# Kernel optimization log

Measured on AMD Instinct MI355X. Metric: run time of the kernel, lower is better.

Reference implementation:

```python
"""One inference step (2 interleaved layers) of a chunk-causal hybrid streaming encoder.

Layer i uses token mixer (i mod 2): layer 0 = stick-breaking attention (no positional
encoding, strictly causal per frame), layer 1 = differential attention with ALiBi and a
block-causal chunk mask (CHUNK = 64). Every layer: pre-RMSNorm -> token mixer -> residual,
pre-RMSNorm -> squared-ReLU MLP (4*D) -> residual. One final RMSNorm.

Inputs:
  x_prompt (BATCH, SEQ, D_MODEL)          first SEQ frames of BATCH new streams (positions 0..SEQ-1)
  x_sample (DEC_BATCH, DEC_SEQ, D_MODEL)  next DEC_SEQ frames of DEC_BATCH running streams
                                          (positions PAST_LEN..PAST_LEN+DEC_SEQ-1)
  cache_k, cache_v (DEPTH, DEC_BATCH, PAST_LEN, D_MODEL)  per-layer K / V rows of the PAST_LEN cached
                                          frames, head-partitioned by that layer's mixer
  weights: norm_attn (DEPTH,D), w_qkv (DEPTH,D,3D), w_o (DEPTH,D,D), lambda_q1/k1/q2/k2
           (DEPTH//2, DIFF_QK_DIM), subln_g (DEPTH//2, DIFF_V_DIM), norm_mlp (DEPTH,D),
           w_up (DEPTH,D,4D), w_down (DEPTH,4D,D), norm_final (D,)
Returns the tuple
  (y_prompt    (BATCH, SEQ, D_MODEL),
   y_sample    (DEC_BATCH, DEC_SEQ, D_MODEL),
   new_k_prompt (DEPTH, BATCH, SEQ, D_MODEL),  new_v_prompt (DEPTH, BATCH, SEQ, D_MODEL),
   new_k_sample (DEPTH, DEC_BATCH, DEC_SEQ, D_MODEL), new_v_sample (DEPTH, DEC_BATCH, DEC_SEQ, D_MODEL))
"""
import math
import jax, jax.numpy as jnp
from jax import lax
import numpy as np

D_MODEL = 2048
BATCH = 4
SEQ = 8192
DEPTH = 2
DEC_BATCH = 8
DEC_SEQ = 16
PAST_LEN = 2048

CHUNK = 64
Q_BLOCK = 128
N_MIXERS = 2
SB_HEADS = 16
SB_HEAD_DIM = D_MODEL // SB_HEADS
DIFF_HEADS = 8
DIFF_QK_DIM = D_MODEL // (2 * DIFF_HEADS)
DIFF_V_DIM = 2 * DIFF_QK_DIM
D_FF = 4 * D_MODEL
N_DIFF_LAYERS = DEPTH // N_MIXERS
NORM_EPS = 1e-6
SUBLN_EPS = 1e-5


def rmsnorm(x, g, eps=NORM_EPS):
    xf = x.astype(jnp.float32)
    y = xf * lax.rsqrt(jnp.mean(xf * xf, axis=-1, keepdims=True) + eps)
    return (y * g.astype(jnp.float32)).astype(x.dtype)


def alibi_slopes(n):
    return jnp.asarray(np.array([2.0 ** (-8.0 * (i + 1) / n) for i in range(n)], dtype=np.float32))


def diff_lambda_init(layer_idx):
    return 0.8 - 0.6 * math.exp(-0.3 * layer_idx)


def stick_breaking_attn(q, k, v, q_pos, k_pos):
    z = jnp.einsum("bqhd,bkhd->bhqk", q.astype(jnp.float32), k.astype(jnp.float32)) * (SB_HEAD_DIM ** -0.5)
    allowed = k_pos[None, :] < q_pos[:, None]
    log_fail = jnp.where(allowed, jax.nn.log_sigmoid(-z), 0.0)
    suffix = lax.cumsum(log_fail, axis=3, reverse=True) - log_fail
    w = jnp.where(allowed, jnp.exp(jax.nn.log_sigmoid(z) + suffix), 0.0)
    out = jnp.einsum("bhqk,bkhd->bqhd", w, v.astype(jnp.float32))
    return out.astype(q.dtype)


def diff_attn(q, k, v, q_pos, k_pos, lam, subln_g, lambda_init):
    B, Tq = q.shape[:2]
    Tk = k.shape[1]
    s = jnp.einsum("bqhd,bkhd->bhqk", q.astype(jnp.float32), k.astype(jnp.float32)) * (DIFF_QK_DIM ** -0.5)
    slopes = jnp.repeat(alibi_slopes(DIFF_HEADS), 2)
    dist = jnp.abs(q_pos[:, None] - k_pos[None, :]).astype(jnp.float32)
    allowed = (k_pos[None, :] // CHUNK) <= (q_pos[:, None] // CHUNK)
    s = jnp.where(allowed, s - slopes[:, None, None] * dist, -jnp.inf)
    p = jax.nn.softmax(s, axis=-1).reshape(B, DIFF_HEADS, 2, Tq, Tk)
    w = p[:, :, 0] - lam * p[:, :, 1]
    o = jnp.einsum("bhqk,bkhd->bqhd", w, v.astype(jnp.float32))
    o = rmsnorm(o, subln_g, SUBLN_EPS) * (1.0 - lambda_init)
    return o.astype(q.dtype)


def sweep_query_blocks(attn_fn, q, q_pos):
    B, T = q.shape[:2]
    if T <= Q_BLOCK:
        return attn_fn(q, q_pos)
    nb = T // Q_BLOCK
    qb = jnp.moveaxis(q.reshape(B, nb, Q_BLOCK, *q.shape[2:]), 1, 0)
    pb = q_pos.reshape(nb, Q_BLOCK)
    ob = lax.map(lambda a: attn_fn(a[0], a[1]), (qb, pb))
    ob = jnp.moveaxis(ob, 0, 1)
    return ob.reshape(B, T, *ob.shape[3:])


def trunk_layer(i, x, past_k, past_v, q_pos, k_pos, g_attn, w_qkv_i, w_o_i,
                lq1, lk1, lq2, lk2, subln_g, g_mlp, w_up_i, w_down_i):
    B, T, _ = x.shape
    h = rmsnorm(x, g_attn)
    q, k, v = jnp.split(h @ w_qkv_i, 3, axis=-1)
    k_all = k if past_k is None else jnp.concatenate([past_k.astype(k.dtype), k], axis=1)
    v_all = v if past_v is None else jnp.concatenate([past_v.astype(v.dtype), v], axis=1)
    Tk = k_all.shape[1]
    if i % N_MIXERS == 0:
        qh = q.reshape(B, T, SB_HEADS, SB_HEAD_DIM)
        kh = k_all.reshape(B, Tk, SB_HEADS, SB_HEAD_DIM)
        vh = v_all.reshape(B, Tk, SB_HEADS, SB_HEAD_DIM)
        fn = lambda qb, pb: stick_breaking_attn(qb, kh, vh, pb, k_pos)
    else:
        j = i // N_MIXERS
        lam = (jnp.exp(jnp.sum(lq1[j].astype(jnp.float32) * lk1[j].astype(jnp.float32)))
               - jnp.exp(jnp.sum(lq2[j].astype(jnp.float32) * lk2[j].astype(jnp.float32)))
               + diff_lambda_init(i))
        qh = q.reshape(B, T, 2 * DIFF_HEADS, DIFF_QK_DIM)
        kh = k_all.reshape(B, Tk, 2 * DIFF_HEADS, DIFF_QK_DIM)
        vh = v_all.reshape(B, Tk, DIFF_HEADS, DIFF_V_DIM)
        g_sub = subln_g[j]
        li = diff_lambda_init(i)
        fn = lambda qb, pb: diff_attn(qb, kh, vh, pb, k_pos, lam, g_sub, li)
    mix = sweep_query_blocks(fn, qh, q_pos).reshape(B, T, D_MODEL)
    x = x + mix @ w_o_i
    h2 = rmsnorm(x, g_mlp)
    x = x + jnp.square(jax.nn.relu(h2 @ w_up_i)) @ w_down_i
    return x, k, v


def setup_inputs(seed: int = 0) -> dict:
    key = jax.random.key(seed)
    ks = jax.random.split(key, 16)
    f32 = jnp.float32
    nd = max(N_DIFF_LAYERS, 1) if DEPTH > 1 else N_DIFF_LAYERS
    return {
        "x_prompt": jax.random.normal(ks[0], (BATCH, SEQ, D_MODEL), f32),
        "x_sample": jax.random.normal(ks[1], (DEC_BATCH, DEC_SEQ, D_MODEL), f32),
        "cache_k": jax.random.normal(ks[2], (DEPTH, DEC_BATCH, PAST_LEN, D_MODEL), f32),
        "cache_v": jax.random.normal(ks[3], (DEPTH, DEC_BATCH, PAST_LEN, D_MODEL), f32),
        "norm_attn": 1.0 + 0.01 * jax.random.normal(ks[4], (DEPTH, D_MODEL), f32),
        "w_qkv": jax.random.normal(ks[5], (DEPTH, D_MODEL, 3 * D_MODEL), f32) * D_MODEL ** -0.5,
        "w_o": jax.random.normal(ks[6], (DEPTH, D_MODEL, D_MODEL), f32) * D_MODEL ** -0.5,
        "lambda_q1": 0.1 * jax.random.normal(ks[7], (nd, DIFF_QK_DIM), f32),
        "lambda_k1": 0.1 * jax.random.normal(ks[8], (nd, DIFF_QK_DIM), f32),
        "lambda_q2": 0.1 * jax.random.normal(ks[9], (nd, DIFF_QK_DIM), f32),
        "lambda_k2": 0.1 * jax.random.normal(ks[10], (nd, DIFF_QK_DIM), f32),
        "subln_g": 1.0 + 0.01 * jax.random.normal(ks[11], (nd, DIFF_V_DIM), f32),
        "norm_mlp": 1.0 + 0.01 * jax.random.normal(ks[12], (DEPTH, D_MODEL), f32),
        "w_up": jax.random.normal(ks[13], (DEPTH, D_MODEL, D_FF), f32) * D_MODEL ** -0.5,
        "w_down": jax.random.normal(ks[14], (DEPTH, D_FF, D_MODEL), f32) * D_FF ** -0.5,
        "norm_final": 1.0 + 0.01 * jax.random.normal(ks[15], (D_MODEL,), f32),
    }


def reference(x_prompt, x_sample, cache_k, cache_v, norm_attn, w_qkv, w_o,
              lambda_q1, lambda_k1, lambda_q2, lambda_k2, subln_g,
              norm_mlp, w_up, w_down, norm_final):
    t_p = x_prompt.shape[1]
    t_s = x_sample.shape[1]
    past = cache_k.shape[2]
    pos_p = jnp.arange(t_p, dtype=jnp.int32)
    pos_s = past + jnp.arange(t_s, dtype=jnp.int32)
    pos_s_keys = jnp.arange(past + t_s, dtype=jnp.int32)
    xp, xs = x_prompt, x_sample
    kp, vp, ksm, vsm = [], [], [], []
    for i in range(DEPTH):
        shared = (norm_attn[i], w_qkv[i], w_o[i], lambda_q1, lambda_k1, lambda_q2, lambda_k2,
                  subln_g, norm_mlp[i], w_up[i], w_down[i])
        xp, k_new, v_new = trunk_layer(i, xp, None, None, pos_p, pos_p, *shared)
        xs, k_s, v_s = trunk_layer(i, xs, cache_k[i], cache_v[i], pos_s, pos_s_keys, *shared)
        kp.append(k_new); vp.append(v_new); ksm.append(k_s); vsm.append(v_s)
    y_prompt = rmsnorm(xp, norm_final)
    y_sample = rmsnorm(xs, norm_final)
    return (y_prompt, y_sample, jnp.stack(kp), jnp.stack(vp), jnp.stack(ksm), jnp.stack(vsm))
```

## Files before the change

kernel.hip:

```cpp
#include <hip/hip_runtime.h>
#include <cstdio>
#include <cstdint>
constexpr int D = 2048, BATCH = 4, SEQ = 8192, DEC_B = 8, DEC_T = 16, PAST = 2048, FF = 8192;
constexpr int MP = BATCH * SEQ;
constexpr int MS = DEC_B * DEC_T;
constexpr int MV = MP + MS;
constexpr int M = 33024;
constexpr size_t QKV_WS_Q = (size_t)451 << 20, QKV_WS_STRIDE = (size_t)129 << 20;
constexpr size_t QKV_OUT_KP = (size_t)MV * D, QKV_OUT_VP = QKV_OUT_KP + 2 * (size_t)MP * D, QKV_OUT_KS = QKV_OUT_VP + 2 * (size_t)MP * D, QKV_OUT_VS = QKV_OUT_KS + 2 * (size_t)MS * D;
namespace pg8 {
#define PG8_LAS __attribute__((address_space(3)))
typedef unsigned short bf16_t;
typedef short bf16x8 __attribute__((ext_vector_type(8)));
typedef float f32x4 __attribute__((ext_vector_type(4)));
typedef unsigned u32x4 __attribute__((ext_vector_type(4)));
constexpr int BM = 256, BK = 64, HALF = 128, HTB = HALF * BK * 2  , STAGE_BYTES = 8 * HTB, NXCD = 8, WGM = 8;

__host__ __device__ __forceinline__ int lds_byte(int r, int c) { const int st = (r >> 4) * 2 + (c >> 5), rr = r & 15, cc = c & 31, ob = rr * 64 + cc * 2; return st * 1024 + (ob ^ (((ob >> 9) & 1) << 5)); }
__host__ __device__ __forceinline__ void stage_rc(int b, int& R, int& C) { const int st = b / 1024, sb = b % 1024, swz = sb ^ (((sb >> 9) & 1) << 5); R = (st >> 1) * 16 + swz / 64; C = (st & 1) * 32 + (swz % 64) / 2; }
__host__ __device__ __forceinline__ int perm32(int rho) { const int n = rho >> 4, i = rho & 15; return 8 * (i >> 2) + 4 * n + (i & 3); }

struct Unit { int pm, pn; };
struct Gemm { const bf16_t* A; const bf16_t* Bt; int M, N, K; };

// ... 3 lines not shown
    __host__ __device__ bool next(int i, Unit& u) const {
        const long L = (long)i * G + c; if (L >= nwg) return false;
        int wgid = (int)L; { const int q = nwg / NXCD, r = nwg % NXCD, xcd = wgid % NXCD, off = wgid / NXCD; wgid = (xcd < r ? xcd * (q + 1) : r * (q + 1) + (xcd - r) * q) + off; }
        const int nig = WGM * nN, gid = wgid / nig, fm = gid * WGM, gsz = (nM - fm) < WGM ? (nM - fm) : WGM;
        u.pm = fm + ((wgid % nig) % gsz); u.pn = (wgid % nig) / gsz; return true;
    }
    __device__ __forceinline__ void a_ready(const Unit&) const {}
    __device__ __forceinline__ void done(const Unit&) const {}
};

__device__ __forceinline__ unsigned cvt_pk_bf16(float lo, float hi) { unsigned r; asm volatile("v_cvt_pk_bf16_f32 %0, %1, %2" : "=v"(r) : "v"(lo), "v"(hi)); return r; }
typedef float f32x2 __attribute__((ext_vector_type(2)));
typedef unsigned u32x2 __attribute__((ext_vector_type(2)));
struct EpiQKV {
    static constexpr bool PERM = true, AFTER_DRAIN = false;
    unsigned char* ws; float* out; int L; float qscale;
    __device__ __forceinline__ void operator()(const f32x4 (&acc)[2][2][4][2], const Unit& u, int wr, int wc, int fr, int fq) const {
        const int row0 = u.pm * BM + wr * 64 + fr; const int t = u.pn >> 3; const int col0 = (u.pn & 7) * BM + wc * 32 + 8 * fq;
        bf16_t* ob = (bf16_t*)(ws + QKV_WS_Q + (size_t)t * QKV_WS_STRIDE);
        float* fp = out + (t == 1 ? QKV_OUT_KP : QKV_OUT_VP) + (size_t)L * MP * D; float* fs = out + (t == 1 ? QKV_OUT_KS : QKV_OUT_VS) + (size_t)L * MS * D;
        const float sc = t == 0 ? qscale : 1.f;
#pragma unroll
        for (int ai = 0; ai < 2; ++ai)
#pragma unroll
            for (int m = 0; m < 4; ++m) { const int row = row0 + ai * HALF + m * 16;
                float* frow = nullptr; if (t != 0) { if (row < MP) frow = fp + (size_t)row * D; else if (row < MV) frow = fs + (size_t)(row - MP) * D; }
                bf16_t* rowp = ob + (size_t)row * D + col0;
#pragma unroll
                for (int bj = 0; bj < 2; ++bj) { const f32x4 v0 = acc[ai][bj][m][0], v1 = acc[ai][bj][m][1];
                    u32x4 w; w.x = cvt_pk_bf16(v0[0] * sc, v0[1] * sc); w.y = cvt_pk_bf16(v0[2] * sc, v0[3] * sc); w.z = cvt_pk_bf16(v1[0] * sc, v1[1] * sc); w.w = cvt_pk_bf16(v1[2] * sc, v1[3] * sc);
                    *(u32x4*)(rowp + bj * HALF) = w;
                    if (frow) { *(f32x4*)(frow + col0 + bj * HALF) = v0; *(f32x4*)(frow + col0 + bj * HALF + 4) = v1; } } }
    }
};
struct EpiResid {
    static constexpr bool PERM = false, AFTER_DRAIN = false;
    const float* rp; const float* rs; float* out;
    __device__ __forceinline__ void operator()(const f32x4 (&acc)[2][2][4][2], const Unit& u, int wr, int wc, int fr, int fq) const {
        const int col0 = u.pn * BM + wc * 32 + 4 * fq;
#pragma unroll
        for (int ai = 0; ai < 2; ++ai)
#pragma unroll
            for (int m = 0; m < 4; ++m) { const int row = u.pm * BM + ai * HALF + wr * 64 + m * 16 + fr;
                if (row < MV) { const float* r = row < MP ? rp + (size_t)row * D : rs + (size_t)(row - MP) * D; float* o = out + (size_t)row * D;
#pragma unroll
                    for (int bj = 0; bj < 2; ++bj)
#pragma unroll
// ... 6 lines not shown
    __device__ __forceinline__ void operator()(const f32x4 (&acc)[2][2][4][2], const Unit& u, int wr, int wc, int fr, int fq) const {
        const int row0 = u.pm * BM + wr * 64 + fr, col0 = u.pn * BM + wc * 32 + 8 * fq;
#pragma unroll
        for (int ai = 0; ai < 2; ++ai)
#pragma unroll
            for (int m = 0; m < 4; ++m) { bf16_t* rowp = O + (size_t)(row0 + ai * HALF + m * 16) * ldc + col0;
#pragma unroll
                for (int bj = 0; bj < 2; ++bj) { f32x4 v0 = acc[ai][bj][m][0], v1 = acc[ai][bj][m][1];
#pragma unroll
                    for (int e = 0; e < 4; ++e) { const float a = fmaxf(v0[e], 0.f), b = fmaxf(v1[e], 0.f); v0[e] = a * a; v1[e] = b * b; }
                    u32x4 w; w.x = cvt_pk_bf16(v0[0], v0[1]); w.y = cvt_pk_bf16(v0[2], v0[3]); w.z = cvt_pk_bf16(v1[0], v1[1]); w.w = cvt_pk_bf16(v1[2], v1[3]);
                    *(u32x4*)(rowp + bj * HALF) = w; } }
    }
};
template <class Epi, class Sched, bool ALIGN_EPI = false, bool SP2 = false>
__device__ __forceinline__ void gemm_phase(PG8_LAS unsigned char* lds, const Gemm g, const Sched& S, const Epi& E) {
    const int tid = threadIdx.x, wid = __builtin_amdgcn_readfirstlane(tid >> 6), lane = tid & 63, wr = wid >> 2, wc = wid & 3, fr = lane & 15, fq = lane >> 4;
    const int K = g.K, nt = K / BK;
    unsigned voffA[2], voffB[2];
#pragma unroll
    for (int i = 0; i < 2; ++i) { int R, C; stage_rc(tid * 16 + i * 8192, R, C); const int Rb = Epi::PERM ? ((R & ~31) + perm32(R & 31)) : R;
        voffA[i] = (unsigned)(R * K + C) * 2u; voffB[i] = (unsigned)(Rb * K + C) * 2u; }
    const size_t kstep = (size_t)(BK * 2);
    const size_t hstep = (size_t)HALF * K * 2;
    const size_t tstep = 2 * hstep;
    const unsigned ldsw = (unsigned)wid * 1024u;
    const int aoff = lds_byte(wr * 64 + fr, fq * 8), boff = lds_byte(wc * 32 + fr, fq * 8);
#define PG8_SA(b, h) (((b) * 2 + (h)) * HTB)
#define PG8_SB(b, h) ((4 + (b) * 2 + (h)) * HTB)
#define PG8_STAGE(bufoff, gbase, voff) do { _Pragma("unroll") for (int _i = 0; _i < 2; ++_i) \
        __builtin_amdgcn_global_load_lds((const unsigned*)((const char*)(gbase) + (voff)[_i]), (PG8_LAS unsigned*)(lds + (bufoff) + ldsw + _i * 8192), 16, 0, 0); } while (0)
#define PG8_LDA(dst, b, h) do { _Pragma("unroll") for (int m = 0; m < 4; ++m) _Pragma("unroll") for (int k = 0; k < 2; ++k) dst[m][k] = *(const PG8_LAS bf16x8*)(lds + PG8_SA(b, h) + aoff + m * 2048 + k * 1024); } while (0)
// ... 111 lines not shown
constexpr int N_PHASES = 15;
constexpr bool ONE_LAUNCH = (MK_N_LAUNCHES == 1);

constexpr size_t MiB = 1u << 20;
constexpr size_t WS_CTL = 0, CTL_ZERO_BYTES = 1 * MiB;
constexpr size_t WS_W = 2 * MiB;
constexpr size_t W_LAYER = 96 * MiB, W_QKV = 0, W_O = 24 * MiB, W_UP = 32 * MiB, W_DN = 64 * MiB;
constexpr size_t WS_XN = 194 * MiB;
constexpr size_t WS_CK = 323 * MiB, WS_CV = 387 * MiB;
constexpr size_t WS_Q = 451 * MiB, WS_K = 580 * MiB, WS_V = 709 * MiB;
constexpr size_t WS_H = WS_Q;
constexpr size_t WS_END = 967 * MiB;
static_assert(WS_H + (size_t)M * FF * 2 <= WS_END && WS_V + (size_t)M * D * 2 <= WS_END && WS_XN + (size_t)M * D * 2 <= WS_CK && WS_W + 2 * W_LAYER <= WS_XN, "d_ws map");
static_assert(QKV_WS_Q == WS_Q && WS_K == WS_Q + QKV_WS_STRIDE && WS_V == WS_Q + 2 * QKV_WS_STRIDE, "QKV epilogue map");
constexpr int CW_TMO = 0;
constexpr int CW_BAR = 4096;

constexpr size_t OUT_Y = 0, OUT_KP = (size_t)MV * D, OUT_VP = OUT_KP + 2 * (size_t)MP * D, OUT_KS = OUT_VP + 2 * (size_t)MP * D, OUT_VS = OUT_KS + 2 * (size_t)MS * D, OUT_END = OUT_VS + 2 * (size_t)MS * D;
static_assert(OUT_KP == QKV_OUT_KP && OUT_VP == QKV_OUT_VP && OUT_KS == QKV_OUT_KS && OUT_VS == QKV_OUT_VS, "QKV epilogue map");

constexpr int RING_OFF = 0, RING_BYTES = 131072;
constexpr int LDSCTL_OFF = RING_BYTES;
constexpr int GTAB_OFF = LDSCTL_OFF + 1024;
constexpr int LDS_BYTES = 147456;
static_assert(GTAB_OFF + 1024 <= LDS_BYTES, "LDS map");

#define GAS __attribute__((address_space(1)))
#define LAS __attribute__((address_space(3)))
typedef unsigned short bf16;
typedef unsigned v4u __attribute__((ext_vector_type(4)));
// ... 14 lines not shown
#define XB_XCNT(j)  (256  + 64 * (j))
#define XB_XSUB(j)  (1280 + 64 * (j))
#define XB_XGEN(j)  (2304 + 64 * (j))
#define XB_TOP      3328
#define XB_TOPGEN   3392
#define XCD_BAR_WORDS 3456
#define XB_SPIN_CAP (1u << 18)

__device__ __forceinline__ unsigned xb_ld(unsigned* p)              { return __hip_atomic_load(p, __ATOMIC_RELAXED, __HIP_MEMORY_SCOPE_AGENT); }
__device__ __forceinline__ unsigned xb_add(unsigned* p, unsigned v) { return __hip_atomic_fetch_add(p, v, __ATOMIC_RELAXED, __HIP_MEMORY_SCOPE_AGENT); }
__device__ __forceinline__ unsigned xb_xcc_id() { return (unsigned)__builtin_amdgcn_s_getreg((3 << 11) | 20) & 0xFu; }
#define XB_SPIN(cond, bar) do { unsigned _sp = 0; while (cond) { __builtin_amdgcn_s_sleep(1); \
    if ((++_sp & 255u) == 0u) { if (xb_ld(&(bar)[XB_TMO])) break; if (_sp > XB_SPIN_CAP) { atomicAdd(&(bar)[XB_TMO], 1u); break; } } } } while (0)

struct XcdBarrier {
    unsigned* bar; unsigned x;
    volatile LAS unsigned* st;
};

__device__ __forceinline__ XcdBarrier xcd_barrier_post(unsigned* bar, volatile LAS unsigned* st) {
    XcdBarrier b; b.bar = bar; b.x = xb_xcc_id(); b.st = st;
    if (threadIdx.x == 0) (void)xb_add(&bar[XB_XCNT(b.x)], 1u);
    return b;
}
__device__ __forceinline__ void xcd_barrier_complete(unsigned* bar, unsigned x, unsigned& nloc, unsigned& nx) {
    const unsigned G = gridDim.x * gridDim.y * gridDim.z;
    unsigned sum, cnt, mine, sp = 0u;
    for (;;) {
        sum = 0u; cnt = 0u; mine = 0u;
#pragma unroll
        for (unsigned j = 0; j < 16; ++j) { const unsigned c = xb_ld(&bar[XB_XCNT(j)]); sum += c; cnt += (c > 0u) ? 1u : 0u; mine = (j == x) ? c : mine; }
        if (sum == G) break;
        __builtin_amdgcn_s_sleep(1);
        if ((++sp & 255u) == 0u) { if (xb_ld(&bar[XB_TMO])) break; if (sp > XB_SPIN_CAP) { atomicAdd(&bar[XB_TMO], 1u); break; } }
    }
    nloc = mine > 0u ? mine : 1u; nx = cnt > 0u ? cnt : 1u;
}

__device__ __forceinline__ void xcd_barrier(const XcdBarrier& b) {
    asm volatile("s_waitcnt vmcnt(0)" ::: "memory");
    __syncthreads();
    if (threadIdx.x == 0) {
        unsigned* bar = b.bar;
        __builtin_amdgcn_s_waitcnt(0);
        unsigned nloc = b.st[0], nx = b.st[1];
        if (nloc == 0u) { xcd_barrier_complete(bar, b.x, nloc, nx); b.st[0] = nloc; b.st[1] = nx; }
        const unsigned old = xb_add(&bar[XB_XSUB(b.x)], 1u);
        const unsigned gen = old / nloc;
        if (old + 1u == (gen + 1u) * nloc) {
            __builtin_amdgcn_fence(__ATOMIC_RELEASE, "agent");
            asm volatile("s_waitcnt vmcnt(0)" ::: "memory");
            const unsigned og = xb_add(&bar[XB_TOP], 1u);
            const unsigned tg = og / nx;
            if (og + 1u == (tg + 1u) * nx) xb_add(&bar[XB_TOPGEN], 1u);
            else XB_SPIN(xb_ld(&bar[XB_TOPGEN]) == tg, bar);
            __builtin_amdgcn_fence(__ATOMIC_ACQUIRE, "agent");
            xb_add(&bar[XB_XGEN(b.x)], 1u);
// ... 139 lines not shown
        for (int w = 0; w < 8; ++w) all &= flags[(it & 1) * 8 + w];
        if (all) break;
        --jt; ++it;
    }
#undef SB_TILE_PTRS
    if (rvalid) {
#pragma unroll
        for (int db = 0; db < 4; ++db)
#pragma unroll
            for (int gq = 0; gq < 4; ++gq) { v2u w; w.x = pk2(o[db][4 * gq], o[db][4 * gq + 1]); w.y = pk2(o[db][4 * gq + 2], o[db][4 * gq + 3]);
                *(v2u*)(Ob + qrow * D + coff + 32 * db + 8 * gq + 4 * hi) = w; }
    }
}

template <bool SAMPLE>
__device__ __forceinline__ void diff_unit(lptr ring, const LAS float* gtab, const bf16* Qb, const bf16* Kb, const bf16* Vb, const bf16* CK, const bf16* CV, bf16* Ob,
                                          int b, int h8, int qb, float lam, int wid, int lane) {
    asm volatile("" : "+v"(lane));
    KVStage<256, 256, 32> st; st.init(wid, lane);
    constexpr int BUF = KVStage<256, 256, 32>::BUF, KBYTES = KVStage<256, 256, 32>::KBYTES, VDB = KVStage<256, 256, 32>::VDB;
    const int r32 = lane & 31, hi = lane >> 5, mp = wid >> 2, sb = wid & 3;
    const int qbase = SAMPLE ? PAST : 128 * qb + 32 * sb;
    const int qpos = qbase + r32;
    const size_t qrow = SAMPLE ? (size_t)(MP + 16 * b + r32) : (size_t)b * SEQ + qpos;
    const bool live = SAMPLE ? (sb == 0) : true;
    const bool rvalid = SAMPLE ? (sb == 0 && r32 < 16) : true;
    const int wchunk = SAMPLE ? 32 : (qbase >> 6);
    const int jt_hi = SAMPLE ? 64 : 4 * qb + 3;
    const int coff = h8 * 256;
    const float slope2 = __builtin_amdgcn_exp2f(-(float)(h8 + 1)) * LOG2E;
    const int xk = (r32 & 15) << 4;
    const lptr qs = ring + 65536 + wid * 8192 + lane * 16;
#pragma unroll
    for (int ks = 0; ks < 8; ++ks) *(LAS bf16x8*)(qs + ks * 1024) = *(const bf16x8*)(Qb + qrow * D + coff + mp * 128 + ks * 16 + hi * 8);
    f32x16 o[8];
#pragma unroll
    for (int i = 0; i < 8; ++i) o[i] = f32x16{};
    float m = -INFINITY, l = 0.f;
#define DF_TILE_PTRS(jt_, kp_, vp_) do { size_t off_; \
        if (!SAMPLE) { off_ = ((size_t)b * SEQ + 32 * (size_t)(jt_)) * D + coff; kp_ = Kb + off_; vp_ = Vb + off_; } \
        else if ((jt_) == 64) { off_ = (size_t)(MP + 16 * b) * D + coff; kp_ = Kb + off_; vp_ = Vb + off_; } \
        else { off_ = ((size_t)b * PAST + 32 * (size_t)(jt_)) * D + coff; kp_ = CK + off_; vp_ = CV + off_; } } while (0)
    { const bf16 *kp, *vp; DF_TILE_PTRS(jt_hi, kp, vp); st.issue(ring, kp, vp, wid); }
    VM_WAIT(); LDS_WAIT(); __syncthreads();
    int it = 0;
    for (int jt = jt_hi; jt >= 0; --jt, ++it) {
        const lptr cur = ring + (it & 1) * BUF, nxt = ring + ((it & 1) ^ 1) * BUF;
        if (jt > 0) { const bf16 *kp, *vp; DF_TILE_PTRS(jt - 1, kp, vp); st.issue(nxt, kp, vp, wid); }
        if (live && (jt >> 1) <= wchunk) {
            f32x16 p = f32x16{};
            { const LAS unsigned char* k0 = cur + r32 * 512 + mp * 256;
#pragma unroll
              for (int ks = 0; ks < 8; ++ks) { const int cb = (ks * 32 + hi * 16) ^ xk;
                  p = __builtin_amdgcn_mfma_f32_32x32x16_bf16(*(const LAS bf16x8*)(k0 + cb), *(const LAS bf16x8*)(qs + ks * 1024), p, 0, 0, 0);
                  if ((ks & 1) == 1) __builtin_amdgcn_sched_barrier(0); } }
            const float dqf = (float)(qpos - 32 * jt - 4 * hi);
#pragma unroll
            for (int r = 0; r < 16; ++r) { const float c = (float)((r & 3) + 8 * (r >> 2)); p[r] = fmaf(-slope2, fabsf(dqf - c), p[r]); }
            if (SAMPLE && jt == 64) {
#pragma unroll
                for (int r = 8; r < 16; ++r) p[r] = -INFINITY; }
            float tm = p[0];
#pragma unroll
// ... 28 lines not shown
#pragma unroll
            for (int e = 0; e < 4; ++e) { const float y = o[db][4 * gq + e] * inv - x[e]; o[db][4 * gq + e] = y; ss += y * y; }
            if ((v & 3) == 3) asm volatile("" ::: "memory"); }
        { float t1; const float t0 = swap_lo(ss, t1); ss = t0 + t1; }
        const float rs = 1.0f / sqrtf(ss * (1.0f / 256.0f) + 1e-5f);
        if (rvalid) {
#pragma unroll
            for (int v = 0; v < 32; ++v) { const int db = v >> 2, gq = v & 3; const int d0 = 32 * db + 8 * gq + 4 * hi; const f32x4 g4 = *(const LAS f32x4*)(gtab + d0);
                v2u w; w.x = pk2(o[db][4 * gq] * rs * g4[0], o[db][4 * gq + 1] * rs * g4[1]); w.y = pk2(o[db][4 * gq + 2] * rs * g4[2], o[db][4 * gq + 3] * rs * g4[3]);
                *(v2u*)(Ob + qrow * D + coff + d0) = w;
                if ((v & 3) == 3) asm volatile("" ::: "memory"); } }
    }
    LDS_WAIT(); __syncthreads();
}
}
__device__ __forceinline__ void transpose_item(const float* W, int K, int N, bf16* WT, LAS float* scr, int item, int lane) {
    const int nblk = N / 32, kb = item / nblk, nb = item % nblk, k0 = 64 * kb, n0 = 32 * nb;
#pragma unroll 8
    for (int i = 0; i < 32; ++i) { const int kk = 2 * i + (lane >> 5); scr[kk * 33 + (lane & 31)] = W[(size_t)(k0 + kk) * N + n0 + (lane & 31)]; }
    LDS_WAIT(); asm volatile("" ::: "memory");
    const int c = lane & 7;
#pragma unroll
    for (int j = 0; j < 4; ++j) { const int n = (lane >> 3) + 8 * j; const LAS float* s = scr + (8 * c) * 33 + n;
        v4u o; o.x = pk2(s[0 * 33], s[1 * 33]); o.y = pk2(s[2 * 33], s[3 * 33]); o.z = pk2(s[4 * 33], s[5 * 33]); o.w = pk2(s[6 * 33], s[7 * 33]);
        *(v4u*)(WT + (size_t)(n0 + n) * K + k0 + 8 * c) = o; }
    LDS_WAIT(); asm volatile("" ::: "memory");
}
__device__ __forceinline__ void xn_rows(const float* srcp, const float* srcs, const float* g, bf16* XN, int gw, int NGW, int lane) {
    for (int m = gw; m < M; m += NGW) {
        v2u* o8 = (v2u*)(XN + (size_t)m * D) + lane;
// ... 61 lines not shown
        for (int r = 0; r < 16; ++r) red[(wave * 16 + r) * 64 + lane] = acc[r];
        LDS_WAIT(); __syncthreads();
        float v0 = 0.f, v1 = 0.f;
#pragma unroll
        for (int w = 0; w < 8; ++w) { v0 += red[(w * 16 + 2 * wave) * 64 + lane]; v1 += red[(w * 16 + 2 * wave + 1) * 64 + lane]; }
        const int r0 = 2 * wave, row0 = MP + 32 * mb + (r0 & 3) + 8 * (r0 >> 2) + 4 * hi, col = 32 * nb + r32;
        E(row0, col, v0); E(row0 + 1, col, v1);
        LDS_WAIT(); __syncthreads();
    }
}

#ifndef PROBE_DUP
#define PROBE_DUP 0
#endif
template <int L>
__device__ __forceinline__ void layer_phases(const Args& args, LAS unsigned char* lds, volatile LAS int* flags, LAS float* gtab, const XcdBarrier& bar, int lo, int hi, int G, int vcu, int tid0, int lane0, int wave) {
#define PHASE_LOCALS int tid = tid0, lane = lane0; asm volatile("" : "+v"(tid), "+v"(lane));
#define IN(k) (lo <= (k) && (k) < hi)
#define SEAM(k) do { if (ONE_LAUNCH && IN(k) && IN((k) + 1)) xcd_barrier(bar); } while (0)
    unsigned char* ws = args.ws;
    const float* x_prompt = args.in[0]; const float* x_sample = args.in[1];
    float* X = args.out + OUT_Y;
    bf16* XN = (bf16*)(ws + WS_XN); bf16* CK = (bf16*)(ws + WS_CK); bf16* CV = (bf16*)(ws + WS_CV);
    bf16* Qb = (bf16*)(ws + WS_Q); bf16* Kb = (bf16*)(ws + WS_K); bf16* Vb = (bf16*)(ws + WS_V); bf16* Hb = (bf16*)(ws + WS_H);
    const int gw = vcu * NWAVES + wave, NGW = G * NWAVES;

        const int pb = 1 + 7 * L;
        unsigned char* wl = ws + WS_W + (size_t)L * W_LAYER;
        const bf16* Wqkv_t = (const bf16*)(wl + W_QKV); const bf16* Wo_t = (const bf16*)(wl + W_O); const bf16* Wup_t = (const bf16*)(wl + W_UP); const bf16* Wdn_t = (const bf16*)(wl + W_DN);
        constexpr bool DUPG = (L == 0) && (PROBE_DUP & 2), DUPA = (L == 0 ? (PROBE_DUP & 8) : (PROBE_DUP & 4)) != 0, DUPT = (L == 0) && (PROBE_DUP & 16);
        bf16* const DUMMY_O = (bf16*)(ws + WS_V + (size_t)M * D * 2);
        float* const DUMMY_X = (float*)(ws + WS_XN);
        if (IN(pb)) { PHASE_LOCALS
#pragma unroll
            for (int rep = 0; rep < (DUPG ? 2 : 1); ++rep) {
            pg8::Gemm g{XN, Wqkv_t, MP, 3 * D, D}; pg8::StaticOrder S; S.init(MP, 3 * D, G, (int)blockIdx.x);
            pg8::EpiQKV E{ws, args.out, L, att::QSCALE};
            pg8::gemm_phase<pg8::EpiQKV, pg8::StaticOrder, PG8_ALIGN, PG8_SP2>(lds + RING_OFF, g, S, E);
            skinny_phase(lds + RING_OFF, XN, Wqkv_t, 3 * D, D, SkQKV{ws, args.out, L, att::QSCALE}, vcu, G, wave, lane);
            }
        }
        SEAM(pb);
        if (IN(pb + 1)) { PHASE_LOCALS
            if (L == 0) {
#pragma unroll
                for (int rep = 0; rep < (DUPA ? 2 : 1); ++rep) { bf16* const Ob = (DUPA && rep == 0) ? DUMMY_O : Qb;
                for (int u = vcu; u < 2048; u += G) att::sb_unit<false>(lds + RING_OFF, flags, Qb, Kb, Vb, CK, CV, Ob, u >> 9, (u >> 5) & 15, u & 31, wave, lane);
                for (int u = vcu; u < 128; u += G) att::sb_unit<true>(lds + RING_OFF, flags, Qb, Kb, Vb, CK, CV, Ob, u >> 4, u & 15, 0, wave, lane);
                }
            } else {
                constexpr float LAMBDA_INIT = 0.35550906759096926f;
                float s1 = args.in[7][lane] * args.in[8][lane] + args.in[7][lane + 64] * args.in[8][lane + 64];
                float s2 = args.in[9][lane] * args.in[10][lane] + args.in[9][lane + 64] * args.in[10][lane + 64];
                s1 = wave_sum(s1); s2 = wave_sum(s2);
                const float lam = expf(s1) - expf(s2) + LAMBDA_INIT;
                if (tid < 256) gtab[tid] = args.in[11][tid] * (1.0f - LAMBDA_INIT);
                LDS_WAIT(); __syncthreads();
#pragma unroll
                for (int rep = 0; rep < (DUPA ? 2 : 1); ++rep) { bf16* const Ob = (DUPA && rep == 0) ? DUMMY_O : Qb;
                for (int idx = vcu; idx < 2048; idx += G) { const int ip = 7 - (idx >> 8), v = idx & 255, grp = v >> 3, s = v & 7; const int qb = 8 * ip + ((ip & 1) ? 7 - s : s);
                    att::diff_unit<false>(lds + RING_OFF, gtab, Qb, Kb, Vb, CK, CV, Ob, grp >> 3, grp & 7, qb, lam, wave, lane); }
                for (int v = vcu; v < 64; v += G) att::diff_unit<true>(lds + RING_OFF, gtab, Qb, Kb, Vb, CK, CV, Ob, v >> 3, v & 7, 0, lam, wave, lane);
                }
            }
        }
        SEAM(pb + 1);
        if (IN(pb + 2)) { PHASE_LOCALS
#pragma unroll
            for (int rep = 0; rep < (DUPG ? 2 : 1); ++rep) {
            pg8::Gemm g{Qb, Wo_t, MP, D, D}; pg8::StaticOrder S; S.init(MP, D, G, (int)blockIdx.x);
            pg8::EpiResid E{L == 0 ? x_prompt : X, L == 0 ? x_sample : X + (size_t)MP * D, X};
            pg8::gemm_phase<pg8::EpiResid, pg8::StaticOrder, PG8_ALIGN, PG8_SP2>(lds + RING_OFF, g, S, E);
            skinny_phase(lds + RING_OFF, Qb, Wo_t, D, D, SkResid{L == 0 ? x_sample : X + (size_t)MP * D, X + (size_t)MP * D}, vcu, G, wave, lane);
            }
        }
        SEAM(pb + 2);
        if (IN(pb + 3)) { PHASE_LOCALS xn_rows(X, X + (size_t)MP * D, args.in[12] + (size_t)L * D, XN, gw, NGW, lane); if (DUPT) xn_rows(X, X + (size_t)MP * D, args.in[12] + (size_t)L * D, XN, gw, NGW, lane); }
        SEAM(pb + 3);
        if (IN(pb + 4)) { PHASE_LOCALS
#pragma unroll
            for (int rep = 0; rep < (DUPG ? 2 : 1); ++rep) {
            pg8::Gemm g{XN, Wup_t, MP, FF, D}; pg8::StaticOrder S; S.init(MP, FF, G, (int)blockIdx.x);
            pg8::EpiRelu2 E{Hb, FF};
            pg8::gemm_phase<pg8::EpiRelu2, pg8::StaticOrder, PG8_ALIGN, PG8_SP2>(lds + RING_OFF, g, S, E);
            skinny_phase(lds + RING_OFF, XN, Wup_t, FF, D, SkRelu2{Hb, FF}, vcu, G, wave, lane);
            }
        }
        SEAM(pb + 4);
        if (IN(pb + 5)) { PHASE_LOCALS
#pragma unroll
            for (int rep = 0; rep < (DUPG ? 2 : 1); ++rep) {
            pg8::Gemm g{Hb, Wdn_t, MP, D, FF}; pg8::StaticOrder S; S.init(MP, D, G, (int)blockIdx.x);
            pg8::EpiResid E{X, X + (size_t)MP * D, (DUPG && rep == 0) ? DUMMY_X : X};
            pg8::gemm_phase<pg8::EpiResid, pg8::StaticOrder, PG8_ALIGN, PG8_SP2>(lds + RING_OFF, g, S, E);
            skinny_phase(lds + RING_OFF, Hb, Wdn_t, D, FF, SkResid{X + (size_t)MP * D, ((DUPG && rep == 0) ? DUMMY_X : X) + (size_t)MP * D}, vcu, G, wave, lane);
            }
        }
        SEAM(pb + 5);
        if (IN(pb + 6)) { PHASE_LOCALS
            if (L == 0) {
#pragma unroll
                for (int rep = 0; rep < (DUPT ? 2 : 1); ++rep) {
                cache_convert(args.in[2] + (size_t)DEC_B * PAST * D, args.in[3] + (size_t)DEC_B * PAST * D, CK, CV, (size_t)vcu * (NWAVES * 64) + tid, (size_t)G * (NWAVES * 64));
                xn_rows(X, X + (size_t)MP * D, args.in[4] + D, XN, gw, NGW, lane); } }
            else final_rows(X, args.in[15], gw, NGW, lane);
        }
        if (L == 0) SEAM(pb + 6);

#undef PHASE_LOCALS
#undef IN
#undef SEAM
}

__global__ void __launch_bounds__(NWAVES * 64, 2) fwd_kernel(Args args) {
    extern __shared__ __attribute__((aligned(16))) unsigned char lds_raw[];
    LAS unsigned char* lds = (LAS unsigned char*)lds_raw;
    volatile LAS unsigned* MISC = (volatile LAS unsigned*)(lds + LDSCTL_OFF);
    volatile LAS int* flags = (volatile LAS int*)(lds + LDSCTL_OFF + 128);
    LAS float* gtab = (LAS float*)(lds + GTAB_OFF);
    const int tid = threadIdx.x, lane = tid & 63, wave = __builtin_amdgcn_readfirstlane(tid >> 6);
    const int G = gridDim.x; const int bx = blockIdx.x; const int vcu = (G % 8 == 0) ? (bx % 8) * (G / 8) + bx / 8 : bx;
    for (int u = tid; u < 128; u += NWAVES * 64) ((LAS unsigned*)(lds + LDSCTL_OFF))[u] = 0u;
    __syncthreads();
    unsigned char* ws = args.ws;
    gu32* ctl = (gu32*)(ws + WS_CTL);
    XcdBarrier bar; bar.bar = (unsigned*)ctl + CW_BAR; bar.x = 0; bar.st = nullptr;
    if (ONE_LAUNCH) bar = xcd_barrier_post((unsigned*)ctl + CW_BAR, MISC + 8);
    const int lo = args.ph_lo, hi = args.ph_hi;
#define IN(k) (lo <= (k) && (k) < hi)
#define SEAM(k) do { if (ONE_LAUNCH && IN(k) && IN((k) + 1)) xcd_barrier(bar); } while (0)
    const float* x_prompt = args.in[0]; const float* x_sample = args.in[1];
    float* X = args.out + OUT_Y;
    bf16* XN = (bf16*)(ws + WS_XN); bf16* CK = (bf16*)(ws + WS_CK); bf16* CV = (bf16*)(ws + WS_CV);
    bf16* Qb = (bf16*)(ws + WS_Q); bf16* Kb = (bf16*)(ws + WS_K); bf16* Vb = (bf16*)(ws + WS_V); bf16* Hb = (bf16*)(ws + WS_H);
    const int gw = vcu * NWAVES + wave, NGW = G * NWAVES;

    if (IN(0)) {
#pragma unroll
        for (int rep = 0; rep < ((PROBE_DUP & 1) ? 2 : 1); ++rep) {
        LAS float* scr = (LAS float*)(lds + RING_OFF + wave * 16384);
        constexpr int I_QKV = (D / 64) * (3 * D / 32), I_O = (D / 64) * (D / 32), I_UP = (D / 64) * (FF / 32), I_DN = (FF / 64) * (D / 32), I_L = I_QKV + I_O + I_UP + I_DN;
        for (int it = gw; it < 2 * I_L; it += NGW) {
            const int L = it / I_L; int r = it % I_L; unsigned char* wl = ws + WS_W + (size_t)L * W_LAYER;
            if (r < I_QKV) { transpose_item(args.in[5] + (size_t)L * D * 3 * D, D, 3 * D, (bf16*)(wl + W_QKV), scr, r, lane); continue; } r -= I_QKV;
            if (r < I_O) { transpose_item(args.in[6] + (size_t)L * D * D, D, D, (bf16*)(wl + W_O), scr, r, lane); continue; } r -= I_O;
            if (r < I_UP) { transpose_item(args.in[13] + (size_t)L * D * FF, D, FF, (bf16*)(wl + W_UP), scr, r, lane); continue; } r -= I_UP;
            transpose_item(args.in[14] + (size_t)L * FF * D, FF, D, (bf16*)(wl + W_DN), scr, r, lane);
        }
        cache_convert(args.in[2], args.in[3], CK, CV, (size_t)vcu * (NWAVES * 64) + tid, (size_t)G * (NWAVES * 64));
        xn_rows(x_prompt, x_sample, args.in[4], XN, gw, NGW, lane);
        for (int i = vcu * (NWAVES * 64) + tid; i < 3 * (M - MV) * D / 8; i += G * (NWAVES * 64)) { const int t = i / ((M - MV) * D / 8), c = i % ((M - MV) * D / 8);
            *(v4u*)(ws + WS_Q + (size_t)t * (WS_K - WS_Q) + ((size_t)MV * D + (size_t)c * 8) * 2) = (v4u){0u, 0u, 0u, 0u}; }
        }
    }
    SEAM(0);

    layer_phases<0>(args, lds, flags, gtab, bar, lo, hi, G, vcu, tid, lane, wave);
    layer_phases<1>(args, lds, flags, gtab, bar, lo, hi, G, vcu, tid, lane, wave);
#undef IN
#undef SEAM
}

extern "C" void kernel_launch(void* const* d_in, const int* in_sizes, int n_in, void* d_out, int out_size, void* d_ws, size_t ws_size, hipStream_t stream) {
    static int grid = 0;
    if (grid == 0) {
        if (n_in != 16 || (size_t)out_size != OUT_END || ws_size < WS_END) { fprintf(stderr, "kernel_launch: unexpected shapes (n_in %d out %d ws %zu)\n", n_in, out_size, ws_size); grid = -1; return; }
        int dev = 0, cus = 0;
        if (hipGetDevice(&dev) != hipSuccess || hipDeviceGetAttribute(&cus, hipDeviceAttributeMultiprocessorCount, dev) != hipSuccess) { grid = -1; return; }
        if (hipFuncSetAttribute((const void*)fwd_kernel, hipFuncAttributeMaxDynamicSharedMemorySize, LDS_BYTES) != hipSuccess) { fprintf(stderr, "kernel_launch: hipFuncSetAttribute failed\n"); grid = -1; return; }
        int per_cu = 0;
        if (hipOccupancyMaxActiveBlocksPerMultiprocessor(&per_cu, (const void*)fwd_kernel, NWAVES * 64, LDS_BYTES) != hipSuccess || per_cu < 1) fprintf(stderr, "kernel_launch: occupancy query says %d\n", per_cu);
        (void)hipGetLastError();
        grid = cus;
// ... 10 lines not shown
```

Measured before the change: 8.799 ms.

## Skip ALiBi-negligible key tiles in differential attention via norm bounds

The QKV GEMM epilogue of layer 1 now records per-batch, per-head upper bounds on key squared norms in control memory using atomicMax. Each differential-attention unit computes its own query norms. It combines the two bounds into a score ceiling, then sets a lower key-tile index below which the ALiBi penalty makes every contribution negligible, and stops the backward key loop there. Attention units are also handed out through per-queue atomic work counters instead of a static strided assignment, and lane/thread ids are recomputed locally. This adds extra epilogue reductions, atomics and a dynamic-dispatch barrier per unit. Correctness depends on the bound being conservative enough.

```diff
diff --git a/kernel.hip b/kernel.hip
--- a/kernel.hip
+++ b/kernel.hip
@@ -41,7 +41,7 @@
 typedef unsigned u32x2 __attribute__((ext_vector_type(2)));
 struct EpiQKV {
     static constexpr bool PERM = true, AFTER_DRAIN = false;
-    unsigned char* ws; float* out; int L; float qscale;
+    unsigned char* ws; float* out; int L; float qscale; unsigned* kn;
     __device__ __forceinline__ void operator()(const f32x4 (&acc)[2][2][4][2], const Unit& u, int wr, int wc, int fr, int fq) const {
         const int row0 = u.pm * BM + wr * 64 + fr; const int t = u.pn >> 3; const int col0 = (u.pn & 7) * BM + wc * 32 + 8 * fq;
         bf16_t* ob = (bf16_t*)(ws + QKV_WS_Q + (size_t)t * QKV_WS_STRIDE);
@@ -58,6 +58,18 @@
                     u32x4 w; w.x = cvt_pk_bf16(v0[0] * sc, v0[1] * sc); w.y = cvt_pk_bf16(v0[2] * sc, v0[3] * sc); w.z = cvt_pk_bf16(v1[0] * sc, v1[1] * sc); w.w = cvt_pk_bf16(v1[2] * sc, v1[3] * sc);
                     *(u32x4*)(rowp + bj * HALF) = w;
                     if (frow) { *(f32x4*)(frow + col0 + bj * HALF) = v0; *(f32x4*)(frow + col0 + bj * HALF + 4) = v1; } } }
+        if (L == 1 && t == 1 && u.pm * BM < MP) {
+#pragma unroll
+            for (int bj = 0; bj < 2; ++bj) { float mx = 0.f;
+#pragma unroll
+                for (int ai = 0; ai < 2; ++ai)
+#pragma unroll
+                    for (int m = 0; m < 4; ++m) { const f32x4 v0 = acc[ai][bj][m][0], v1 = acc[ai][bj][m][1];
+                        float sq = (v0[0] * v0[0] + v0[1] * v0[1]) + (v0[2] * v0[2] + v0[3] * v0[3]) + (v1[0] * v1[0] + v1[1] * v1[1]) + (v1[2] * v1[2] + v1[3] * v1[3]);
+                        sq += __shfl_xor(sq, 16); sq += __shfl_xor(sq, 32); mx = fmaxf(mx, sq); }
+                mx = fmaxf(mx, __shfl_xor(mx, 1)); mx = fmaxf(mx, __shfl_xor(mx, 2)); mx = fmaxf(mx, __shfl_xor(mx, 4)); mx = fmaxf(mx, __shfl_xor(mx, 8));
+                if (fr == 0 && fq == 0) atomicMax(kn + (((u.pm * BM) / SEQ) * 16 + (u.pn & 7) * 2 + bj) * 4 + wc, __float_as_uint(mx)); }
+        }
     }
 };
 struct EpiResid {
@@ -94,8 +106,8 @@
     }
 };
 template <class Epi, class Sched, bool ALIGN_EPI = false, bool SP2 = false>
-__device__ __forceinline__ void gemm_phase(PG8_LAS unsigned char* lds, const Gemm g, const Sched& S, const Epi& E) {
-    const int tid = threadIdx.x, wid = __builtin_amdgcn_readfirstlane(tid >> 6), lane = tid & 63, wr = wid >> 2, wc = wid & 3, fr = lane & 15, fq = lane >> 4;
+__device__ __forceinline__ void gemm_phase(PG8_LAS unsigned char* lds, const Gemm g, const Sched& S, const Epi& E, int wid_in, int lane_in) {
+    const int wid = wid_in, lane = lane_in, tid = wid_in * 64 + lane_in,     wr = wid >> 2, wc = wid & 3, fr = lane & 15, fq = lane >> 4;
     const int K = g.K, nt = K / BK;
     unsigned voffA[2], voffB[2];
 #pragma unroll
@@ -237,6 +249,8 @@
 static_assert(WS_H + (size_t)M * FF * 2 <= WS_END && WS_V + (size_t)M * D * 2 <= WS_END && WS_XN + (size_t)M * D * 2 <= WS_CK && WS_W + 2 * W_LAYER <= WS_XN, "d_ws map");
 static_assert(QKV_WS_Q == WS_Q && WS_K == WS_Q + QKV_WS_STRIDE && WS_V == WS_Q + 2 * QKV_WS_STRIDE, "QKV epilogue map");
 constexpr int CW_TMO = 0;
+constexpr int CW_KN = 1024;
+constexpr int CW_QH = 2048;
 constexpr int CW_BAR = 4096;
 
 constexpr size_t OUT_Y = 0, OUT_KP = (size_t)MV * D, OUT_VP = OUT_KP + 2 * (size_t)MP * D, OUT_KS = OUT_VP + 2 * (size_t)MP * D, OUT_VS = OUT_KS + 2 * (size_t)MS * D, OUT_END = OUT_VS + 2 * (size_t)MS * D;
@@ -281,13 +295,14 @@
     if ((++_sp & 255u) == 0u) { if (xb_ld(&(bar)[XB_TMO])) break; if (_sp > XB_SPIN_CAP) { atomicAdd(&(bar)[XB_TMO], 1u); break; } } } } while (0)
 
 struct XcdBarrier {
-    unsigned* bar; unsigned x;
+    unsigned* bar; unsigned x; int wave;
     volatile LAS unsigned* st;
 };
 
-__device__ __forceinline__ XcdBarrier xcd_barrier_post(unsigned* bar, volatile LAS unsigned* st) {
-    XcdBarrier b; b.bar = bar; b.x = xb_xcc_id(); b.st = st;
-    if (threadIdx.x == 0) (void)xb_add(&bar[XB_XCNT(b.x)], 1u);
+__device__ __forceinline__ bool xb_thread0(int wave) { return wave == 0 && __builtin_amdgcn_mbcnt_hi(~0u, __builtin_amdgcn_mbcnt_lo(~0u, 0u)) == 0u; }
+__device__ __forceinline__ XcdBarrier xcd_barrier_post(unsigned* bar, volatile LAS unsigned* st, int wave) {
+    XcdBarrier b; b.bar = bar; b.x = xb_xcc_id(); b.st = st; b.wave = wave;
+    if (xb_thread0(wave)) (void)xb_add(&bar[XB_XCNT(b.x)], 1u);
     return b;
 }
 __device__ __forceinline__ void xcd_barrier_complete(unsigned* bar, unsigned x, unsigned& nloc, unsigned& nx) {
@@ -307,7 +322,7 @@
 __device__ __forceinline__ void xcd_barrier(const XcdBarrier& b) {
     asm volatile("s_waitcnt vmcnt(0)" ::: "memory");
     __syncthreads();
-    if (threadIdx.x == 0) {
+    if (xb_thread0(b.wave)) {
         unsigned* bar = b.bar;
         __builtin_amdgcn_s_waitcnt(0);
         unsigned nloc = b.st[0], nx = b.st[1];
@@ -477,7 +492,7 @@
 }
 
 template <bool SAMPLE>
-__device__ __forceinline__ void diff_unit(lptr ring, const LAS float* gtab, const bf16* Qb, const bf16* Kb, const bf16* Vb, const bf16* CK, const bf16* CV, bf16* Ob,
+__device__ __forceinline__ void diff_unit(lptr ring, const LAS float* gtab, volatile LAS float* qn, const float* kn, const bf16* Qb, const bf16* Kb, const bf16* Vb, const bf16* CK, const bf16* CV, bf16* Ob,
                                           int b, int h8, int qb, float lam, int wid, int lane) {
     asm volatile("" : "+v"(lane));
     KVStage<256, 256, 32> st; st.init(wid, lane);
@@ -494,8 +509,16 @@
     const float slope2 = __builtin_amdgcn_exp2f(-(float)(h8 + 1)) * LOG2E;
     const int xk = (r32 & 15) << 4;
     const lptr qs = ring + 65536 + wid * 8192 + lane * 16;
-#pragma unroll
-    for (int ks = 0; ks < 8; ++ks) *(LAS bf16x8*)(qs + ks * 1024) = *(const bf16x8*)(Qb + qrow * D + coff + mp * 128 + ks * 16 + hi * 8);
+    float q2 = 0.f;
+#pragma unroll
+    for (int ks = 0; ks < 8; ++ks) { const bf16x8 qf = *(const bf16x8*)(Qb + qrow * D + coff + mp * 128 + ks * 16 + hi * 8); *(LAS bf16x8*)(qs + ks * 1024) = qf;
+        if (!SAMPLE) {
+#pragma unroll
+            for (int e = 0; e < 8; ++e) { const float x = __uint_as_float((unsigned)(unsigned short)qf[e] << 16); q2 = fmaf(x, x, q2); } } }
+    if (!SAMPLE) {
+        { float t1; const float t0 = swap_lo(q2, t1); q2 = t0 + t1; }
+        q2 = fmaxf(q2, __shfl_xor(q2, 1)); q2 = fmaxf(q2, __shfl_xor(q2, 2)); q2 = fmaxf(q2, __shfl_xor(q2, 4)); q2 = fmaxf(q2, __shfl_xor(q2, 8)); q2 = fmaxf(q2, __shfl_xor(q2, 16));
+        if (lane == 0) qn[wid] = q2; }
     f32x16 o[8];
 #pragma unroll
     for (int i = 0; i < 8; ++i) o[i] = f32x16{};
@@ -506,10 +529,21 @@
         else { off_ = ((size_t)b * PAST + 32 * (size_t)(jt_)) * D + coff; kp_ = CK + off_; vp_ = CV + off_; } } while (0)
     { const bf16 *kp, *vp; DF_TILE_PTRS(jt_hi, kp, vp); st.issue(ring, kp, vp, wid); }
     VM_WAIT(); LDS_WAIT(); __syncthreads();
+    int jt_lo = 0;
+    if (!SAMPLE) {
+        const float* knb = kn + (b * 16 + 2 * h8) * 4;
+        const float k0s = (knb[0] + knb[1]) + (knb[2] + knb[3]), k1s = (knb[4] + knb[5]) + (knb[6] + knb[7]);
+        const float q0m = fmaxf(fmaxf(qn[0], qn[1]), fmaxf(qn[2], qn[3])), q1m = fmaxf(fmaxf(qn[4], qn[5]), fmaxf(qn[6], qn[7]));
+        const float Z = 1.02f * sqrtf(fmaxf(q0m * k0s, q1m * k1s));
+        const float nneed = (154.f + 2.f * Z) / slope2;
+        const float lo = floorf(((float)(128 * qb) - nneed) * (1.0f / 32.0f));
+        jt_lo = lo > 0.f ? (int)lo : 0;
+        jt_lo = __builtin_amdgcn_readfirstlane(jt_lo);
+    }
     int it = 0;
-    for (int jt = jt_hi; jt >= 0; --jt, ++it) {
+    for (int jt = jt_hi; jt >= jt_lo; --jt, ++it) {
         const lptr cur = ring + (it & 1) * BUF, nxt = ring + ((it & 1) ^ 1) * BUF;
-        if (jt > 0) { const bf16 *kp, *vp; DF_TILE_PTRS(jt - 1, kp, vp); st.issue(nxt, kp, vp, wid); }
+        if (jt > jt_lo) { const bf16 *kp, *vp; DF_TILE_PTRS(jt - 1, kp, vp); st.issue(nxt, kp, vp, wid); }
         if (live && (jt >> 1) <= wchunk) {
             f32x16 p = f32x16{};
             { const LAS unsigned char* k0 = cur + r32 * 512 + mp * 256;
@@ -568,6 +602,7 @@
     LDS_WAIT(); __syncthreads();
 }
 }
+__device__ __forceinline__ int lane_id_fresh() { int l; asm volatile("v_mbcnt_lo_u32_b32 %0, -1, 0\n\tv_mbcnt_hi_u32_b32 %0, -1, %0" : "=v"(l)); return l; }
 __device__ __forceinline__ void transpose_item(const float* W, int K, int N, bf16* WT, LAS float* scr, int item, int lane) {
     const int nblk = N / 32, kb = item / nblk, nb = item % nblk, k0 = 64 * kb, n0 = 32 * nb;
 #pragma unroll 8
@@ -659,8 +694,8 @@
 #define PROBE_DUP 0
 #endif
 template <int L>
-__device__ __forceinline__ void layer_phases(const Args& args, LAS unsigned char* lds, volatile LAS int* flags, LAS float* gtab, const XcdBarrier& bar, int lo, int hi, int G, int vcu, int tid0, int lane0, int wave) {
-#define PHASE_LOCALS int tid = tid0, lane = lane0; asm volatile("" : "+v"(tid), "+v"(lane));
+__device__ __forceinline__ void layer_phases(const Args& args, LAS unsigned char* lds, volatile LAS int* flags, LAS float* gtab, const XcdBarrier& bar, int lo, int hi, int G, int vcu, int wave) {
+#define PHASE_LOCALS const int lane = lane_id_fresh(); const int tid = wave * 64 + lane;
 #define IN(k) (lo <= (k) && (k) < hi)
 #define SEAM(k) do { if (ONE_LAUNCH && IN(k) && IN((k) + 1)) xcd_barrier(bar); } while (0)
     unsigned char* ws = args.ws;
@@ -680,8 +715,8 @@
 #pragma unroll
             for (int rep = 0; rep < (DUPG ? 2 : 1); ++rep) {
             pg8::Gemm g{XN, Wqkv_t, MP, 3 * D, D}; pg8::StaticOrder S; S.init(MP, 3 * D, G, (int)blockIdx.x);
-            pg8::EpiQKV E{ws, args.out, L, att::QSCALE};
-            pg8::gemm_phase<pg8::EpiQKV, pg8::StaticOrder, PG8_ALIGN, PG8_SP2>(lds + RING_OFF, g, S, E);
+            pg8::EpiQKV E{ws, args.out, L, att::QSCALE, (unsigned*)(ws + WS_CTL) + CW_KN};
+            pg8::gemm_phase<pg8::EpiQKV, pg8::StaticOrder, PG8_ALIGN, PG8_SP2>(lds + RING_OFF, g, S, E, wave, lane);
             skinny_phase(lds + RING_OFF, XN, Wqkv_t, 3 * D, D, SkQKV{ws, args.out, L, att::QSCALE}, vcu, G, wave, lane);
             }
         }
@@ -703,9 +738,22 @@
                 LDS_WAIT(); __syncthreads();
 #pragma unroll
                 for (int rep = 0; rep < (DUPA ? 2 : 1); ++rep) { bf16* const Ob = (DUPA && rep == 0) ? DUMMY_O : Qb;
-                for (int idx = vcu; idx < 2048; idx += G) { const int ip = 7 - (idx >> 8), v = idx & 255, grp = v >> 3, s = v & 7; const int qb = 8 * ip + ((ip & 1) ? 7 - s : s);
-                    att::diff_unit<false>(lds + RING_OFF, gtab, Qb, Kb, Vb, CK, CV, Ob, grp >> 3, grp & 7, qb, lam, wave, lane); }
-                for (int v = vcu; v < 64; v += G) att::diff_unit<true>(lds + RING_OFF, gtab, Qb, Kb, Vb, CK, CV, Ob, v >> 3, v & 7, 0, lam, wave, lane);
+                volatile LAS float* qn = (volatile LAS float*)(lds + LDSCTL_OFF + 192);
+                volatile LAS int* qslot = (volatile LAS int*)(lds + LDSCTL_OFF + 224);
+                const float* kn = (const float*)(ws + WS_CTL) + CW_KN;
+                const unsigned q0 = xb_xcc_id() & 7u;
+                for (unsigned qk = 0; qk < 8; ++qk) { const unsigned q = (q0 + qk) & 7u; unsigned* head = (unsigned*)(ws + WS_CTL) + CW_QH + 64 * q + 16 * (DUPA ? rep : 0);
+                    for (;;) {
+                        if (tid == 0) *qslot = (int)atomicAdd(head, 1u);
+                        LDS_WAIT(); __syncthreads();
+                        const int e = *qslot;
+                        __syncthreads();
+                        if (e >= 264) break;
+                        if (e < 256) { const int qb = 63 - (e >> 2), g4 = e & 3; const int b = 2 * (q >> 2) + (g4 & 1), h8 = (g4 & 2) ? 7 - (q & 3) : (q & 3);
+                            att::diff_unit<false>(lds + RING_OFF, gtab, qn, kn, Qb, Kb, Vb, CK, CV, Ob, b, h8, qb, lam, wave, lane); }
+                        else att::diff_unit<true>(lds + RING_OFF, gtab, qn, kn, Qb, Kb, Vb, CK, CV, Ob, e - 256, q, 0, lam, wave, lane);
+                    }
+                }
                 }
             }
         }
@@ -715,7 +763,7 @@
             for (int rep = 0; rep < (DUPG ? 2 : 1); ++rep) {
             pg8::Gemm g{Qb, Wo_t, MP, D, D}; pg8::StaticOrder S; S.init(MP, D, G, (int)blockIdx.x);
             pg8::EpiResid E{L == 0 ? x_prompt : X, L == 0 ? x_sample : X + (size_t)MP * D, X};
-            pg8::gemm_phase<pg8::EpiResid, pg8::StaticOrder, PG8_ALIGN, PG8_SP2>(lds + RING_OFF, g, S, E);
+            pg8::gemm_phase<pg8::EpiResid, pg8::StaticOrder, PG8_ALIGN, PG8_SP2>(lds + RING_OFF, g, S, E, wave, lane);
             skinny_phase(lds + RING_OFF, Qb, Wo_t, D, D, SkResid{L == 0 ? x_sample : X + (size_t)MP * D, X + (size_t)MP * D}, vcu, G, wave, lane);
             }
         }
@@ -727,7 +775,7 @@
             for (int rep = 0; rep < (DUPG ? 2 : 1); ++rep) {
             pg8::Gemm g{XN, Wup_t, MP, FF, D}; pg8::StaticOrder S; S.init(MP, FF, G, (int)blockIdx.x);
             pg8::EpiRelu2 E{Hb, FF};
-            pg8::gemm_phase<pg8::EpiRelu2, pg8::StaticOrder, PG8_ALIGN, PG8_SP2>(lds + RING_OFF, g, S, E);
+            pg8::gemm_phase<pg8::EpiRelu2, pg8::StaticOrder, PG8_ALIGN, PG8_SP2>(lds + RING_OFF, g, S, E, wave, lane);
             skinny_phase(lds + RING_OFF, XN, Wup_t, FF, D, SkRelu2{Hb, FF}, vcu, G, wave, lane);
             }
         }
@@ -737,7 +785,7 @@
             for (int rep = 0; rep < (DUPG ? 2 : 1); ++rep) {
             pg8::Gemm g{Hb, Wdn_t, MP, D, FF}; pg8::StaticOrder S; S.init(MP, D, G, (int)blockIdx.x);
             pg8::EpiResid E{X, X + (size_t)MP * D, (DUPG && rep == 0) ? DUMMY_X : X};
-            pg8::gemm_phase<pg8::EpiResid, pg8::StaticOrder, PG8_ALIGN, PG8_SP2>(lds + RING_OFF, g, S, E);
+            pg8::gemm_phase<pg8::EpiResid, pg8::StaticOrder, PG8_ALIGN, PG8_SP2>(lds + RING_OFF, g, S, E, wave, lane);
             skinny_phase(lds + RING_OFF, Hb, Wdn_t, D, FF, SkResid{X + (size_t)MP * D, ((DUPG && rep == 0) ? DUMMY_X : X) + (size_t)MP * D}, vcu, G, wave, lane);
             }
         }
@@ -763,14 +811,15 @@
     volatile LAS unsigned* MISC = (volatile LAS unsigned*)(lds + LDSCTL_OFF);
     volatile LAS int* flags = (volatile LAS int*)(lds + LDSCTL_OFF + 128);
     LAS float* gtab = (LAS float*)(lds + GTAB_OFF);
-    const int tid = threadIdx.x, lane = tid & 63, wave = __builtin_amdgcn_readfirstlane(tid >> 6);
+    const int wave = __builtin_amdgcn_readfirstlane((int)threadIdx.x >> 6);
+    const int lane = lane_id_fresh(); const int tid = wave * 64 + lane;
     const int G = gridDim.x; const int bx = blockIdx.x; const int vcu = (G % 8 == 0) ? (bx % 8) * (G / 8) + bx / 8 : bx;
     for (int u = tid; u < 128; u += NWAVES * 64) ((LAS unsigned*)(lds + LDSCTL_OFF))[u] = 0u;
     __syncthreads();
     unsigned char* ws = args.ws;
     gu32* ctl = (gu32*)(ws + WS_CTL);
-    XcdBarrier bar; bar.bar = (unsigned*)ctl + CW_BAR; bar.x = 0; bar.st = nullptr;
-    if (ONE_LAUNCH) bar = xcd_barrier_post((unsigned*)ctl + CW_BAR, MISC + 8);
+    XcdBarrier bar; bar.bar = (unsigned*)ctl + CW_BAR; bar.x = 0; bar.st = nullptr; bar.wave = wave;
+    if (ONE_LAUNCH) bar = xcd_barrier_post((unsigned*)ctl + CW_BAR, MISC + 8, wave);
     const int lo = args.ph_lo, hi = args.ph_hi;
 #define IN(k) (lo <= (k) && (k) < hi)
 #define SEAM(k) do { if (ONE_LAUNCH && IN(k) && IN((k) + 1)) xcd_barrier(bar); } while (0)
@@ -800,8 +849,8 @@
     }
     SEAM(0);
 
-    layer_phases<0>(args, lds, flags, gtab, bar, lo, hi, G, vcu, tid, lane, wave);
-    layer_phases<1>(args, lds, flags, gtab, bar, lo, hi, G, vcu, tid, lane, wave);
+    layer_phases<0>(args, lds, flags, gtab, bar, lo, hi, G, vcu, wave);
+    layer_phases<1>(args, lds, flags, gtab, bar, lo, hi, G, vcu, wave);
 #undef IN
 #undef SEAM
 }
```

After: 8.228 ms. -6.5%, faster.
